# Performance work log

Hardware: AMD Instinct MI355X
Metric: run time of the kernel (lower is better)

The kernel has to match this reference:

```python
import math
import jax, jax.numpy as jnp
from jax import lax
import numpy as np

D_MODEL = 1024
BATCH = 2
SEQ = 8192
DEPTH = 2

GRID_W = 64
CTX_LEN = 256
SSM_WIDTH = 3 * D_MODEL // 8
SSM_GROUP = 16
SSM_GROUPS = SSM_WIDTH // SSM_GROUP
SSM_STATE = 64
FNET_WIDTH = D_MODEL // 4
FNET_GROUPS = 4
FNET_GROUP = FNET_WIDTH // FNET_GROUPS
HEAD_DIM = 64
NA_WIDTH = 3 * D_MODEL // 8
NA_HEADS = NA_WIDTH // HEAD_DIM
IN_WIDTH = SSM_WIDTH + FNET_WIDTH + 3 * NA_WIDTH
NA_ROWS_MAX = 8
NA_COLS = 16
RPB_ROWS = 2 * NA_ROWS_MAX - 1
RPB_COLS = 2 * NA_COLS - 1
ROPE_BASE = 10000.0
D_FF = -(-8 * D_MODEL // (3 * 256)) * 256
EPS = 1e-6


def rmsnorm(x, g):
    x32 = x.astype(jnp.float32)
    y = x32 * lax.rsqrt(jnp.mean(x32 * x32, axis=-1, keepdims=True) + EPS)
    return (y * g.astype(jnp.float32)).astype(x.dtype)


def modulate(x, shift, scale):
    return x * (1 + scale) + shift


def axial_rope(x, row, col):
    half = HEAD_DIM // 2
    quarter = half // 2
    freqs = ROPE_BASE ** (-jnp.arange(quarter, dtype=jnp.float32) / quarter)

    def rot(xs, pos):
        ang = pos.astype(jnp.float32)[:, None] * freqs
        cos = jnp.cos(ang)[None, :, None, :]
        sin = jnp.sin(ang)[None, :, None, :]
        x1, x2 = xs[..., :quarter], xs[..., quarter:]
        return jnp.concatenate([x1 * cos - x2 * sin, x2 * cos + x1 * sin], axis=-1)

    x32 = x.astype(jnp.float32)
    return jnp.concatenate([rot(x32[..., :half], row), rot(x32[..., half:], col)], axis=-1).astype(x.dtype)


def ssm_discretise(a_re, a_im, log_dt, b_re, b_im):
    lam = lax.complex(a_re.astype(jnp.float32), a_im.astype(jnp.float32))
    dt = jnp.exp(log_dt.astype(jnp.float32))[:, None]
    lam_bar = jnp.exp(lam * dt)
    bmat = lax.complex(b_re.astype(jnp.float32), b_im.astype(jnp.float32))
    b_bar = ((lam_bar - 1) / lam)[..., None] * bmat
    return lam_bar, b_bar


def ssm_scan(lam_bar, bu, h0, reverse):
    if h0 is not None:
        edge = -1 if reverse else 0
        bu = bu.at[:, edge].add(lam_bar * h0)
    a = jnp.broadcast_to(lam_bar, bu.shape)

    def combine(e1, e2):
        a1, b1 = e1
        a2, b2 = e2
        return a1 * a2, a2 * b1 + b2

    _, h = lax.associative_scan(combine, (a, bu), axis=1, reverse=reverse)
    return h


def s5_mixer(u, uc, a_re, a_im, log_dt, b_re, b_im, c_re, c_im, d_skip, w_glu, need_ctx_out):
    B, L, _ = u.shape
    Lc = uc.shape[1]
    u32 = u.astype(jnp.float32)
    uc32 = uc.astype(jnp.float32)
    ug = u32.reshape(B, L, SSM_GROUPS, SSM_GROUP).astype(jnp.complex64)
    ucg = uc32.reshape(B, Lc, SSM_GROUPS, SSM_GROUP).astype(jnp.complex64)
    dsk = d_skip.astype(jnp.float32)
    y = u32 * dsk
    yc = uc32 * dsk if need_ctx_out else None
    for direction in range(2):
        rev = direction == 1
        lam_bar, b_bar = ssm_discretise(a_re[direction], a_im[direction], log_dt[direction],
                                        b_re[direction], b_im[direction])
        cmat = lax.complex(c_re[direction].astype(jnp.float32), c_im[direction].astype(jnp.float32))
        hc = ssm_scan(lam_bar, jnp.einsum('gph,blgh->blgp', b_bar, ucg), None, rev)
        h0 = hc[:, 0] if rev else hc[:, -1]
        h = ssm_scan(lam_bar, jnp.einsum('gph,blgh->blgp', b_bar, ug), h0, rev)
        y = y + jnp.einsum('ghp,blgp->blgh', cmat, h).real.reshape(B, L, SSM_WIDTH)
        if need_ctx_out:
            yc = yc + jnp.einsum('ghp,blgp->blgh', cmat, hc).real.reshape(B, Lc, SSM_WIDTH)

    def glu(z):
        z = jax.nn.gelu(z).astype(u.dtype)
        return z * jax.nn.sigmoid(z @ w_glu)

    return glu(y), (glu(yc) if need_ctx_out else None)


def fnet_mixer(f, w_fourier):
    B, L, _ = f.shape
    fg = f.astype(jnp.float32).reshape(B, L, FNET_GROUPS, FNET_GROUP)
    mixed = jnp.fft.fft2(fg, axes=(1, 3), norm="ortho").real.reshape(B, L, FNET_WIDTH)
    return mixed.astype(f.dtype) @ w_fourier


def na_latent(q, k, v, kc, vc, rpb):
    B, L, H, d = q.shape
    R = L // GRID_W
    wr = min(NA_ROWS_MAX, R)
    nwin = wr * NA_COLS
    qg = q.reshape(B, R, GRID_W, H, d)
    kg = k.reshape(B, R, GRID_W, H, d)
    vg = v.reshape(B, R, GRID_W, H, d)
    cols = jnp.arange(GRID_W)
    col_start = jnp.clip(cols - NA_COLS // 2, 0, GRID_W - NA_COLS)
    col_idx = col_start[:, None] + jnp.arange(NA_COLS)
    dc = col_idx - cols[:, None] + (NA_COLS - 1)
    scale = d ** -0.5

    def row_block(args):
        r, q_row = args
        rs = jnp.clip(r - wr // 2, 0, R - wr)
        k_rows = lax.dynamic_slice_in_dim(kg, rs, wr, axis=1)
        v_rows = lax.dynamic_slice_in_dim(vg, rs, wr, axis=1)
        k_win = k_rows[:, :, col_idx]
        v_win = v_rows[:, :, col_idx]
        dr = rs + jnp.arange(wr) - r + (NA_ROWS_MAX - 1)
        bias = rpb[:, dr[:, None, None], dc[None]]
        bias = jnp.transpose(bias, (0, 2, 1, 3)).astype(jnp.float32)
        s_win = jnp.einsum('bqhd,bwqkhd->bhqwk', q_row, k_win).astype(jnp.float32) * scale + bias[None]
        s_win = s_win.reshape(B, H, GRID_W, nwin)
        s_ctx = jnp.einsum('bqhd,bchd->bhqc', q_row, kc).astype(jnp.float32) * scale
        p = jax.nn.softmax(jnp.concatenate([s_win, s_ctx], axis=-1), axis=-1).astype(q.dtype)
        p_win = p[..., :nwin].reshape(B, H, GRID_W, wr, NA_COLS)
        p_ctx = p[..., nwin:]
        return (jnp.einsum('bhqwk,bwqkhd->bqhd', p_win, v_win)
                + jnp.einsum('bhqc,bchd->bqhd', p_ctx, vc))

    o = lax.map(row_block, (jnp.arange(R), jnp.moveaxis(qg, 1, 0)))
    return jnp.moveaxis(o, 0, 1).reshape(B, L, H * d)


def na_context(qc, kc, vc):
    B, Lc, H, d = qc.shape
    s = jnp.einsum('bqhd,bkhd->bhqk', qc, kc).astype(jnp.float32) * d ** -0.5
    p = jax.nn.softmax(s, axis=-1).astype(qc.dtype)
    return jnp.einsum('bhqk,bkhd->bqhd', p, vc).reshape(B, Lc, H * d)


def swiglu(h, w_gate, w_up, w_down):
    return (jax.nn.silu(h @ w_gate) * (h @ w_up)) @ w_down


def trunk_layer(x, xc, c, c_ctx, row, col, w_mod, b_mod, g_pre_mix, g_post_mix, w_in,
                ssm_a_re, ssm_a_im, ssm_log_dt, ssm_b_re, ssm_b_im, ssm_c_re, ssm_c_im, ssm_d, w_glu,
                w_fourier, na_rpb, w_out, g_pre_ffn, g_post_ffn, w_ffn_gate, w_ffn_up, w_ffn_down, last):
    B, L, _ = x.shape
    Lc = xc.shape[1]
    mod = (jax.nn.silu(c) @ w_mod + b_mod)[:, None, :]
    mod_c = jax.nn.silu(c_ctx) @ w_mod + b_mod
    sh1, sc1, g1, sh2, sc2, g2 = jnp.split(mod, 6, axis=-1)
    sh1c, sc1c, g1c, sh2c, sc2c, g2c = jnp.split(mod_c, 6, axis=-1)

    h = modulate(rmsnorm(x, g_pre_mix), sh1, sc1) @ w_in
    hc = modulate(rmsnorm(xc, g_pre_mix), sh1c, sc1c) @ w_in
    splits = list(np.cumsum([SSM_WIDTH, FNET_WIDTH, NA_WIDTH, NA_WIDTH]))
    u, f, q, k, v = jnp.split(h, splits, axis=-1)
    uc, fc, qc, kc, vc = jnp.split(hc, splits, axis=-1)

    y_ssm, yc_ssm = s5_mixer(u, uc, ssm_a_re, ssm_a_im, ssm_log_dt, ssm_b_re, ssm_b_im,
                             ssm_c_re, ssm_c_im, ssm_d, w_glu, not last)
    y_fft = fnet_mixer(f, w_fourier)
    q = axial_rope(q.reshape(B, L, NA_HEADS, HEAD_DIM), row, col)
    k = axial_rope(k.reshape(B, L, NA_HEADS, HEAD_DIM), row, col)
    v = v.reshape(B, L, NA_HEADS, HEAD_DIM)
    kc = kc.reshape(B, Lc, NA_HEADS, HEAD_DIM)
    vc = vc.reshape(B, Lc, NA_HEADS, HEAD_DIM)
    y_na = na_latent(q, k, v, kc, vc, na_rpb)
    o = jnp.concatenate([y_ssm, y_fft, y_na], axis=-1) @ w_out
    x = x + g1 * rmsnorm(o, g_post_mix)
    if not last:
        y_fft_c = fnet_mixer(fc, w_fourier)
        y_na_c = na_context(qc.reshape(B, Lc, NA_HEADS, HEAD_DIM), kc, vc)
        oc = jnp.concatenate([yc_ssm, y_fft_c, y_na_c], axis=-1) @ w_out
        xc = xc + g1c * rmsnorm(oc, g_post_mix)

    x = x + g2 * rmsnorm(swiglu(modulate(rmsnorm(x, g_pre_ffn), sh2, sc2), w_ffn_gate, w_ffn_up, w_ffn_down), g_post_ffn)
    if not last:
        xc = xc + g2c * rmsnorm(swiglu(modulate(rmsnorm(xc, g_pre_ffn), sh2c, sc2c), w_ffn_gate, w_ffn_up, w_ffn_down), g_post_ffn)
    else:
        xc = None
    return x, xc


def setup_inputs(seed: int = 0) -> dict:
    key = jax.random.key(seed)
    ks = jax.random.split(key, 26)
    f32 = jnp.float32

    def nrm(k, shape, scale):
        return jax.random.normal(k, shape, f32) * scale

    G, P, Hc = SSM_GROUPS, SSM_STATE, SSM_GROUP
    n_idx = jnp.arange(P, dtype=f32)
    return {
        "x": nrm(ks[0], (BATCH, SEQ, D_MODEL), 1.0),
        "c": nrm(ks[1], (BATCH, D_MODEL), 1.0),
        "ctx": nrm(ks[2], (BATCH, CTX_LEN, D_MODEL), 1.0),
        "c_ctx": nrm(ks[3], (D_MODEL,), 1.0),
        "w_mod": nrm(ks[4], (DEPTH, D_MODEL, 6 * D_MODEL), D_MODEL ** -0.5),
        "b_mod": nrm(ks[5], (DEPTH, 6 * D_MODEL), 0.01),
        "g_pre_mix": 1.0 + nrm(ks[6], (DEPTH, D_MODEL), 0.1),
        "g_post_mix": 1.0 + nrm(ks[7], (DEPTH, D_MODEL), 0.1),
        "w_in": nrm(ks[8], (DEPTH, D_MODEL, IN_WIDTH), D_MODEL ** -0.5),
        "ssm_a_re": -0.5 + nrm(ks[9], (DEPTH, 2, G, P), 0.01),
        "ssm_a_im": math.pi * n_idx + nrm(ks[10], (DEPTH, 2, G, P), 0.01),
        "ssm_log_dt": jax.random.uniform(ks[11], (DEPTH, 2, G), f32, math.log(1e-3), math.log(1e-1)),
        "ssm_b_re": nrm(ks[12], (DEPTH, 2, G, P, Hc), (2 * Hc) ** -0.5),
        "ssm_b_im": nrm(ks[13], (DEPTH, 2, G, P, Hc), (2 * Hc) ** -0.5),
        "ssm_c_re": nrm(ks[14], (DEPTH, 2, G, Hc, P), (2 * P) ** -0.5),
        "ssm_c_im": nrm(ks[15], (DEPTH, 2, G, Hc, P), (2 * P) ** -0.5),
        "ssm_d": nrm(ks[16], (DEPTH, SSM_WIDTH), 1.0),
        "w_glu": nrm(ks[17], (DEPTH, SSM_WIDTH, SSM_WIDTH), SSM_WIDTH ** -0.5),
        "w_fourier": nrm(ks[18], (DEPTH, FNET_WIDTH, FNET_WIDTH), FNET_WIDTH ** -0.5),
        "na_rpb": nrm(ks[19], (DEPTH, NA_HEADS, RPB_ROWS, RPB_COLS), 0.02),
        "w_out": nrm(ks[20], (DEPTH, D_MODEL, D_MODEL), D_MODEL ** -0.5),
        "g_pre_ffn": 1.0 + nrm(ks[21], (DEPTH, D_MODEL), 0.1),
        "g_post_ffn": 1.0 + nrm(ks[22], (DEPTH, D_MODEL), 0.1),
        "w_ffn_gate": nrm(ks[23], (DEPTH, D_MODEL, D_FF), D_MODEL ** -0.5),
        "w_ffn_up": nrm(ks[24], (DEPTH, D_MODEL, D_FF), D_MODEL ** -0.5),
        "w_ffn_down": nrm(ks[25], (DEPTH, D_FF, D_MODEL), D_FF ** -0.5),
    }


def reference(x, c, ctx, c_ctx, w_mod, b_mod, g_pre_mix, g_post_mix, w_in,
              ssm_a_re, ssm_a_im, ssm_log_dt, ssm_b_re, ssm_b_im, ssm_c_re, ssm_c_im, ssm_d, w_glu,
              w_fourier, na_rpb, w_out, g_pre_ffn, g_post_ffn, w_ffn_gate, w_ffn_up, w_ffn_down):
    L = x.shape[1]
    t = jnp.arange(L)
    row = t // GRID_W
    col = t % GRID_W
# ... rest of the reference not shown
```

## Files before the change

### kernel.hip

```cpp
#include <hip/hip_runtime.h>
#include <hip/hip_bf16.h>
#include <hip/hip_cooperative_groups.h>
#include <cstdio>
#include <cstdint>
namespace cg = cooperative_groups;

#ifndef MK_MULTI
#define MK_MULTI 0
#endif

typedef __attribute__((ext_vector_type(8))) short bf16x8;
typedef __attribute__((ext_vector_type(4))) float f32x4;
typedef __attribute__((ext_vector_type(16))) float f32x16;
typedef unsigned short u16;
typedef __attribute__((ext_vector_type(4))) unsigned u32x4;

#define DEV __device__ __forceinline__


constexpr int DM = 1024, SEQ = 8192, LCX = 256;
constexpr int NLAT = 2 * SEQ, NCTX = 2 * LCX, MR = NLAT + NCTX;
constexpr int INW = 1792, DFF = 2816;
constexpr int TCH = 32, NCH = MR / TCH;
constexpr int NPH = 22;
// ... 42 lines not shown
  float* out;
  char* ws;
  DEV u16* wt_in() const { return (u16*)(ws + O_wt_in); }
  DEV u16* wt_out() const { return (u16*)(ws + O_wt_out); }
  DEV u16* wt_glu() const { return (u16*)(ws + O_wt_glu); }
  DEV u16* wt_gu() const { return (u16*)(ws + O_wt_gu); }
  DEV u16* wt_dn() const { return (u16*)(ws + O_wt_dn); }
  DEV u16* A_out() const { return (u16*)(ws + O_A_out); }
  DEV u16* A_end() const { return (u16*)(ws + O_A_end); }
  DEV u16* D128() const { return (u16*)(ws + O_D128); }
  DEV u16* D256() const { return (u16*)(ws + O_D256); }
  DEV u16* Tmat() const { return (u16*)(ws + O_Tmat); }
  DEV u16* MWt() const { return (u16*)(ws + O_MWt); }
  DEV u16* abuf() const { return (u16*)(ws + O_abuf); }
  DEV u16* UB() const { return (u16*)(ws + O_UB); }
  DEV u16* fbuf() const { return (u16*)(ws + O_fbuf); }
  DEV u16* qbuf() const { return (u16*)(ws + O_qbuf); }
  DEV u16* kbuf() const { return (u16*)(ws + O_kbuf); }
  DEV u16* vT() const { return (u16*)(ws + O_vT); }
  DEV u16* vTc() const { return (u16*)(ws + O_vTc); }
  DEV u16* zbuf() const { return (u16*)(ws + O_zbuf); }
  DEV u16* A1() const { return (u16*)(ws + O_A1); }
  DEV u16* Gbuf() const { return (u16*)(ws + O_Gbuf); }
  DEV u16* ycat() const { return (u16*)(ws + O_ycat); }
  DEV u16* obuf() const { return (u16*)(ws + O_obuf); }
  DEV u16* hidden() const { return (u16*)(ws + O_hidden); }
  DEV float* lamT() const { return (float*)(ws + O_lamT); }
  DEV float* mod() const { return (float*)(ws + O_mod); }
  DEV float* xctx() const { return (float*)(ws + O_xctx); }
  DEV float* E() const { return (float*)(ws + O_E); }
  DEV float* Ktau() const { return (float*)(ws + O_Ktau); }
};

DEV int g_tid() { int t = threadIdx.x; asm volatile("" : "+v"(t)); return t; }
DEV u16 f2bf(float f) { unsigned u = __float_as_uint(f); u += 0x7fffu + ((u >> 16) & 1u); return (u16)(u >> 16); }
DEV float bf2f(u16 h) { return __uint_as_float(((unsigned)h) << 16); }
DEV unsigned pack2(float a, float b) { return (unsigned)f2bf(a) | ((unsigned)f2bf(b) << 16); }
DEV void store_bf4(u16* p, float a, float b, float c, float d) { uint2 v; v.x = pack2(a, b); v.y = pack2(c, d); *(uint2*)p = v; }
DEV float wave_sum(float v) {
#pragma unroll
  for (int o = 32; o >= 1; o >>= 1) v += __shfl_xor(v, o);
  return v;
}
DEV float hw_sin_rev(float r) { return __builtin_amdgcn_sinf(r); }
DEV float hw_cos_rev(float r) { return __builtin_amdgcn_cosf(r); }

template <int BMODE, class Epi>
DEV void gemm_tile(const u16* A, int lda, const u16* B, int ldb, int K, int n0, int m0, int mmax, char* smem,
                   const Epi& epi) {
  const int tid = g_tid(), lane = tid & 63, w = tid >> 6;
  const int wn = w & 1, wm = w >> 1;
  f32x16 acc[2][2];
#pragma unroll
  for (int i = 0; i < 2; ++i)
#pragma unroll
    for (int j = 0; j < 2; ++j)
#pragma unroll
      for (int r = 0; r < 16; ++r) acc[i][j][r] = 0.f;
#define GT_GL1(S, I, K0)                                                                                  \
  {                                                                                                        \
    const int id = tid + 256 * (I);                                                                        \
    const int r = id >> 3, ch = id & 7;                                                                    \
    S##a##I = *(const u32x4*)(A + (size_t)(n0 + r) * lda + (K0) + ch * 8);                                 \
    if (BMODE == 0) {                                                                                      \
      int m = m0 + r;                                                                                      \
      m = m < mmax ? m : mmax - 1;                                                                         \
// ... 160 lines not shown
  BIG_MFMA(h)
  bf16x8 fa0, fa1, fa2, fa3, fb0, fb1, fb2, fb3, ha0, ha1, ha2, ha3, hb0, hb1, hb2, hb3;
  fb2 = fb3 = hb2 = hb3 = bf16x8{0, 0, 0, 0, 0, 0, 0, 0};
  const int nk = K >> 5;
  const int klast = K - 32;
  BIG_GLOAD(p, 0)
  BIG_GLOAD(q, 32)
  BIG_SSTORE(p, 0)
  __syncthreads();
  for (int kt = 0; kt < nk; kt += 2) {
    {
      int k0 = (kt + 2) << 5;
      k0 = k0 > klast ? klast : k0;
      BIG_GLOAD(p, k0)
    }
    BIG_COMPUTE(0)
    BIG_SSTORE(q, 1)
    __syncthreads();
    {
      int k0 = (kt + 3) << 5;
      k0 = k0 > klast ? klast : k0;
      BIG_GLOAD(q, k0)
    }
    BIG_COMPUTE(1)
    BIG_SSTORE(p, 0)
    __syncthreads();
  }
  epi(acc, n0 + wn * 128, m0 + wm * 32 * NJ, lane);
}


template <int NJ, class Epi>
DEV void big_gemm_phase(const u16* A, int lda, const u16* B, int ldb, int K, int NF, int G, int bid, int nblk, char* smem,
                        const Epi& epi) {
  constexpr int TT = 64 * NJ;
  const int NT = MR / TT;
  if (nblk == 256) {
    const int xcd = bid & 7, slot = bid >> 3;
    const int rem = NT % 8;
    const int TPX = NT / 8 + (xcd < rem ? 1 : 0);
    const int t0 = xcd * (NT / 8) + (xcd < rem ? xcd : rem);
    for (int j = slot; j < NF * TPX; j += 32) {
      int f = (j / (G * TPX)) * G + j % G;
      int t = t0 + (j / G) % TPX;
      gemm_big<NJ>(A, lda, B, ldb, K, f * 256, t * TT, smem, epi);
    }
  } else {
    for (int job = bid; job < NF * NT; job += nblk) gemm_big<NJ>(A, lda, B, ldb, K, (job % NF) * 256, (job / NF) * TT, smem, epi);
  }
}

template <int NI, int NJ, class F>
DEV void for_quads(f32x16 (&acc)[NI][NJ], int nW, int mW, int lane, F f) {
#pragma unroll
  for (int i = 0; i < NI; ++i)
#pragma unroll
    for (int j = 0; j < NJ; ++j)
#pragma unroll
      for (int q = 0; q < 4; ++q) {
        int nf = nW + i * 32 + 8 * q + 4 * (lane >> 5);
        int m = mW + j * 32 + (lane & 31);
        f(nf, m, acc[i][j][4 * q], acc[i][j][4 * q + 1], acc[i][j][4 * q + 2], acc[i][j][4 * q + 3]);
      }
}

struct EpiInproj {
  const Params& P;
  template <int NI, int NJ>
  DEV void operator()(f32x16 (&acc)[NI][NJ], int nW, int mW, int lane) const {
    const int hi = lane >> 5;
#pragma unroll
    for (int i = 0; i < NI; ++i) {
      const int nt = nW + i * 32;
#pragma unroll
      for (int j = 0; j < NJ; ++j) {
// ... 230 lines not shown

constexpr int PREP_TR = 2852;
constexpr int PREP_KF = 24 * 63;
constexpr int PREP_WC = 24 * 2 * 32;
constexpr int PREP_WE = 24 * 2 * 8;
constexpr int PREP_MW = 64;
constexpr int PREP_N = PREP_TR + PREP_KF + PREP_WC + PREP_WE + PREP_MW;
constexpr int EXPAND_N = 24 * 32;

DEV void prep_job(const Params& P, int layer, int job, char* smem) {
  const int tid = g_tid();
  if (job < PREP_TR) {
    int j = job;
    if (j < 448) { transpose_tile(P.w_in + (size_t)layer * DM * INW, DM, INW, P.wt_in(), 0, j / 28, j % 28, smem); return; }
    j -= 448;
    if (j < 256) { transpose_tile(P.w_out + (size_t)layer * DM * DM, DM, DM, P.wt_out(), 0, j / 16, j % 16, smem); return; }
    j -= 256;
    if (j < 36) { transpose_tile(P.w_glu + (size_t)layer * 384 * 384, 384, 384, P.wt_glu(), 0, j / 6, j % 6, smem); return; }
    j -= 36;
    if (j < 704) { transpose_tile(P.w_gate + (size_t)layer * DM * DFF, DM, DFF, P.wt_gu(), 1, j / 44, j % 44, smem); return; }
    j -= 704;
    if (j < 704) { transpose_tile(P.w_up + (size_t)layer * DM * DFF, DM, DFF, P.wt_gu(), 2, j / 44, j % 44, smem); return; }
    j -= 704;
    transpose_tile(P.w_down + (size_t)layer * DFF * DM, DFF, DM, P.wt_dn(), 0, j / 16, j % 16, smem);
    return;
  }
  job -= PREP_TR;
  float* sf = (float*)smem;
  if (job < PREP_KF) {
    const int g = job / 63, delta = job % 63 - 31;
    const int ad = delta < 0 ? -delta : delta;
    float* sQ = sf;
    float* sCQ = sf + 256;
    if (tid < 128) {
      int dir = tid >> 6, p = tid & 63;
      int ix = ((layer * 2 + dir) * 24 + g) * 64 + p;
      float are = P.a_re[ix], aim = P.a_im[ix], dt = expf(P.log_dt[(layer * 2 + dir) * 24 + g]);
      float pr, pi, fr, fi;
      lam_pow(are, aim, dt, ad, pr, pi);
      zoh_factor(are, aim, dt, fr, fi);
      sQ[(dir * 64 + p) * 2 + 0] = pr * fr - pi * fi;
      sQ[(dir * 64 + p) * 2 + 1] = pr * fi + pi * fr;
    }
    __syncthreads();
#pragma unroll
    for (int i = 0; i < 8; ++i) {
      int e = tid + 256 * i;
      int dir = e >> 10, h = (e >> 6) & 15, p = e & 63;
      size_t ci = ((size_t)(((layer * 2 + dir) * 24 + g) * 16 + h)) * 64 + p;
      float cr = P.c_re[ci], cim = P.c_im[ci];
      float qr = sQ[(dir * 64 + p) * 2], qi = sQ[(dir * 64 + p) * 2 + 1];
      sCQ[e * 2 + 0] = cr * qr - cim * qi;
      sCQ[e * 2 + 1] = cr * qi + cim * qr;
    }
    __syncthreads();
    const int h = tid >> 4, hp = tid & 15;
    float val = 0.f;
#pragma unroll
    for (int dir = 0; dir < 2; ++dir) {
      bool need = dir == 0 ? (delta >= 0) : (delta <= 0);
      if (need) {
        const float* br = P.b_re + ((size_t)(((layer * 2 + dir) * 24 + g) * 64)) * 16 + hp;
        const float* bi = P.b_im + ((size_t)(((layer * 2 + dir) * 24 + g) * 64)) * 16 + hp;
        const float* cq = sCQ + ((dir * 16 + h) * 64) * 2;
#pragma unroll 16
        for (int p = 0; p < 64; ++p) val += cq[p * 2] * br[p * 16] - cq[p * 2 + 1] * bi[p * 16];
      }
    }
    if (delta == 0 && h == hp) val += P.ssm_d[layer * 384 + g * 16 + h];
    P.Ktau()[(size_t)job * 256 + tid] = val;
    __syncthreads();
    return;
  }
  job -= PREP_KF;
  if (job < PREP_WC) {
    const int j = job & 31, dir = (job >> 5) & 1, g = job >> 6;
    float* sP = sf;
    if (tid < 64) {
      int p = tid;
      int ix = ((layer * 2 + dir) * 24 + g) * 64 + p;
      float are = P.a_re[ix], aim = P.a_im[ix], dt = expf(P.log_dt[(layer * 2 + dir) * 24 + g]);
      float pr, pi;
      lam_pow(are, aim, dt, dir == 0 ? j + 1 : 32 - j, pr, pi);
      sP[p * 2] = pr;
      sP[p * 2 + 1] = pi;
      if (j == 0) {
        float tr, ti;
        lam_pow(are, aim, dt, 32, tr, ti);
        P.lamT()[((dir * 24 + g) * 64 + p) * 2] = tr;
        P.lamT()[((dir * 24 + g) * 64 + p) * 2 + 1] = ti;
      }
    }
    __syncthreads();
#pragma unroll
    for (int i = 0; i < 8; ++i) {
      int e = tid + 256 * i;
// ... 21 lines not shown
      zoh_factor(are, aim, dt, fr, fi);
      sP[(jj * 64 + p) * 2] = pr * fr - pi * fi;
      sP[(jj * 64 + p) * 2 + 1] = pr * fi + pi * fr;
    }
    __syncthreads();
    {
      const int prow = tid >> 1, half = tid & 1, p = prow >> 1, ri = prow & 1;
      const size_t bbase = ((size_t)(((layer * 2 + dir) * 24 + g) * 64 + p)) * 16;
      u16* dst = P.A_end() + ((size_t)(g * 256 + dir * 128 + prow)) * 512 + jq * 64 + half * 32;
#pragma unroll
      for (int q = 0; q < 2; ++q) {
        int jj = half * 2 + q;
        float pr = sP[(jj * 64 + p) * 2], pi = sP[(jj * 64 + p) * 2 + 1];
        unsigned pk[8];
#pragma unroll
        for (int h2 = 0; h2 < 8; ++h2) {
          float b0r = P.b_re[bbase + 2 * h2], b0i = P.b_im[bbase + 2 * h2];
          float b1r = P.b_re[bbase + 2 * h2 + 1], b1i = P.b_im[bbase + 2 * h2 + 1];
          float v0 = ri == 0 ? (pr * b0r - pi * b0i) : (pr * b0i + pi * b0r);
          float v1 = ri == 0 ? (pr * b1r - pi * b1i) : (pr * b1i + pi * b1r);
          pk[h2] = pack2(v0, v1);
        }
        *(uint4*)(dst + q * 16) = make_uint4(pk[0], pk[1], pk[2], pk[3]);
        *(uint4*)(dst + q * 16 + 8) = make_uint4(pk[4], pk[5], pk[6], pk[7]);
      }
    }
    __syncthreads();
    return;
  }
  job -= PREP_WE;
  {
    const int nb = job & 7, g = (job >> 3) & 3, ri = job >> 5;
    const float* wf = P.w_fourier + (size_t)layer * 256 * 256;
    const int n = nb * 32 + (tid >> 3), jg = tid & 7;
    unsigned pk[4];
#pragma unroll
    for (int jp = 0; jp < 4; ++jp) {
      float sum2[2];
#pragma unroll
      for (int q = 0; q < 2; ++q) {
        int j = jg * 8 + jp * 2 + q;
        float sum = 0.f;
        for (int m = 0; m < 64; ++m) {
          float fr = (float)((m * j) & 63) * (1.f / 64.f);
          float tr = ri ? hw_sin_rev(fr) : hw_cos_rev(fr);
          sum += tr * wf[(size_t)(g * 64 + m) * 256 + n];
        }
        sum2[q] = sum;
      }
      pk[jp] = pack2(sum2[0], sum2[1]);
    }
    *(uint4*)(P.MWt() + (size_t)n * 512 + ri * 256 + g * 64 + jg * 8) = make_uint4(pk[0], pk[1], pk[2], pk[3]);
  }
}

DEV void expand_job(const Params& P, int job) {
  const int tid = g_tid();
  const int g = job >> 5, t = job & 31;
  const int h = tid >> 4, cgp = tid & 15;
  u16* dst = P.A_out() + ((size_t)(g * 512 + t * 16 + h)) * 768 + cgp * 32;
#pragma unroll
  for (int q = 0; q < 2; ++q) {
    int sidx = cgp * 2 + q;
    int dI = t - sidx + 31;
    const float4* src = (const float4*)(P.Ktau() + ((size_t)(g * 63 + dI)) * 256 + h * 16);
    float4 a = src[0], b = src[1], c = src[2], d = src[3];
    *(uint4*)(dst + q * 16) = make_uint4(pack2(a.x, a.y), pack2(a.z, a.w), pack2(b.x, b.y), pack2(b.z, b.w));
    *(uint4*)(dst + q * 16 + 8) = make_uint4(pack2(c.x, c.y), pack2(c.z, c.w), pack2(d.x, d.y), pack2(d.z, d.w));
  }
}

constexpr int CONST_MOD = 384, CONST_D128 = 16, CONST_D256 = 64, CONST_T = 1024;
constexpr int CONST_N = CONST_MOD + CONST_D128 + CONST_D256 + CONST_T;

DEV void const_job(const Params& P, int job, char* smem) {
  const int tid = g_tid();
  if (job < CONST_MOD) {
    const int layer = job / 192, cb = job % 192;
    float* sv = (float*)smem;
    float* red = sv + 3 * 1024;
    for (int i = tid; i < 3 * 1024; i += 256) {
      int v = i >> 10, k = i & 1023;
      float cv = v < 2 ? P.c[v * 1024 + k] : P.c_ctx[k];
      sv[i] = cv / (1.f + __expf(-cv));
    }
// ... 247 lines not shown
#pragma unroll
      for (int i = 0; i < 4; ++i) {
        p[t * 4 + i] = __expf(s[t][i] - mnew);
        psum += p[t * 4 + i];
      }
    lrun = lrun * alpha + psum;
    bf16x8 pf;
#pragma unroll
    for (int e = 0; e < 8; ++e) pf[e] = (short)f2bf(p[e]);
#pragma unroll
    for (int d = 0; d < 4; ++d) o[d] *= alpha;
    pvmma(o[0], x.v0a, x.v0b, pf);
    pvmma(o[1], x.v1a, x.v1b, pf);
    pvmma(o[2], x.v2a, x.v2b, pf);
    pvmma(o[3], x.v3a, x.v3b, pf);
  };
  KV ka, kb2;
  loadkv(ka, 0);
  for (int kb = 0; kb < nblk; kb += 2) {
    loadkv(kb2, kb + 1);
    step(ka, kb);
    loadkv(ka, kb + 2);
    step(kb2, kb + 1);
  }
  float l = lrun + __shfl_xor(lrun, 16);
  l += __shfl_xor(l, 32);
  const float inv = 1.f / l;
#pragma unroll
  for (int d = 0; d < 4; ++d)
    store_bf4(P.ycat() + (size_t)mq * DM + 640 + h * 64 + d * 16 + g * 4, o[d][0] * inv, o[d][1] * inv, o[d][2] * inv,
              o[d][3] * inv);
}

DEV void carry_wave(const Params& P, int wjob, int lane) {
  const int pg = wjob & 7;
  int combo = wjob >> 3;
  const int g = combo % 24;
  combo /= 24;
  const int dir = combo & 1, b = combo >> 1;
  const int p = pg * 8 + (lane & 7), seg = lane >> 3;
  const float lr = P.lamT()[((dir * 24 + g) * 64 + p) * 2], li = P.lamT()[((dir * 24 + g) * 64 + p) * 2 + 1];
  auto chunk_of = [&](int n) {
    if (n < 8) return 512 + b * 8 + (dir ? 7 - n : n);
    int c = n - 8;
    return b * 256 + (dir ? 255 - c : c);
  };
  float cr = 0.f, ci = 0.f;
#pragma unroll 1
  for (int bt = 0; bt < 3; ++bt) {
    float2 e[11];
#pragma unroll
    for (int i = 0; i < 11; ++i) {
      size_t row = (size_t)(g * NCH + chunk_of(seg * 33 + bt * 11 + i));
      e[i] = *(const float2*)(P.E() + row * 256 + dir * 128 + p * 2);
    }
#pragma unroll
    for (int i = 0; i < 11; ++i) {
      float nr = lr * cr - li * ci + e[i].x, ni = lr * ci + li * cr + e[i].y;
      cr = nr;
      ci = ni;
    }
  }
  float sr = lr, si = li;
#pragma unroll
  for (int k = 0; k < 5; ++k) {
    float t = sr * sr - si * si;
// ... 2 lines not shown
  }
  const float l33r = sr * lr - si * li, l33i = sr * li + si * lr;
  float stR = 0.f, stI = 0.f;
#pragma unroll
  for (int k = 1; k < 8; ++k) {
    int src = (lane - 8) & 63;
    float pr_ = __shfl(stR, src), pi_ = __shfl(stI, src), er = __shfl(cr, src), ei = __shfl(ci, src);
    if (seg == k) {
      stR = l33r * pr_ - l33i * pi_ + er;
      stI = l33r * pi_ + l33i * pr_ + ei;
    }
  }
  cr = stR;
  ci = stI;
#pragma unroll 1
  for (int bt = 0; bt < 3; ++bt) {
    float2 e[11];
#pragma unroll
    for (int i = 0; i < 11; ++i) {
      size_t row = (size_t)(g * NCH + chunk_of(seg * 33 + bt * 11 + i));
      e[i] = *(const float2*)(P.E() + row * 256 + dir * 128 + p * 2);
    }
#pragma unroll
    for (int i = 0; i < 11; ++i) {
      size_t row = (size_t)(g * NCH + chunk_of(seg * 33 + bt * 11 + i));
      *(unsigned*)(P.UB() + row * 768 + 512 + dir * 128 + p * 2) = pack2(cr, ci);
      float nr = lr * cr - li * ci + e[i].x, ni = lr * ci + li * cr + e[i].y;
      cr = nr;
      ci = ni;
    }
  }
}

DEV void run_phase(const Params& P, int ph, int bid, int nblk, char* smem) {
  const int lane = g_tid() & 63, w = g_tid() >> 6;
  if (ph == 0) {
    for (int job = bid; job < CONST_N + PREP_N; job += nblk) {
      if (job < CONST_N) const_job(P, job, smem);
      else prep_job(P, 0, job - CONST_N, smem);
    }
    return;
  }
  if (ph == 1) {
    for (int job = bid; job < MR / 16 + EXPAND_N; job += nblk) {
      if (job < MR / 16) rowop(P, 0, 0, (job * 4 + w) * NR, lane);
      else expand_job(P, job - MR / 16);
    }
    return;
  }
  const int layer = (ph - 2) / 10, sub = (ph - 2) % 10;
  switch (sub) {
    case 0: {
      EpiInproj epi{P};
      big_gemm_phase<2>(P.wt_in(), DM, P.abuf(), DM, DM, 7, 7, bid, nblk, smem, epi);
      if (layer == 1)
        for (int job = bid; job < EXPAND_N; job += nblk) expand_job(P, job);
    } break;
    case 1: {
      const int J0 = 1536, J1 = J0 + 48, J2 = J1 + 240, J3 = J2 + 512, J4 = J3 + 16;
      for (int job = bid; job < J4; job += nblk) {
        if (job < J0) {
          int r = job & 127, bh = job >> 7;
          attn_wave(P, layer, false, bh / 6, bh % 6, r, w, lane);
        } else if (job < J1) {
          int j = job - J0;
          int qb = j & 3, bh = j >> 2;
          attn_wave(P, layer, true, bh / 6, bh % 6, 0, qb * 4 + w, lane);
        } else if (job < J2) {
          int j = job - J1;
          int g = j / 10, t = j % 10;
          EpiSsmEnd epi{P.E() + (size_t)g * NCH * 256};
          gemm_tile<0>(P.A_end() + (size_t)g * 256 * 512, 512, P.UB() + (size_t)g * NCH * 768, 768, 512, (t & 1) * 128,
                           (t >> 1) * 128, NCH, smem, epi);
        } else if (job < J3) {
          int j = job - J2;
          int b = j >> 8, t = j & 255;
          EpiFnetA epi{P.A1() + (size_t)b * 128 * 128 * 256};
          gemm_tile<1>(P.D128(), 128, P.fbuf() + (size_t)b * SEQ * 256, 64 * 256, 128, (t & 1) * 128, (t >> 1) * 128,
                          64 * 256, smem, epi);
        } else {
          int j = job - J3;
          int b = j >> 3, t = j & 7;
          EpiFnetCtx epi{P.Gbuf() + (size_t)(NLAT + b * LCX) * 512};
          gemm_tile<1>(P.D256(), 256, P.fbuf() + (size_t)(NLAT + b * LCX) * 256, 256, 256, (t & 3) * 128, (t >> 2) * 128,
                          256, smem, epi);
        }
      }
    } break;
    case 2: {
      for (int job = bid; job < 192; job += nblk) carry_wave(P, job * 4 + w, lane);
    } break;
    case 3: {
      for (int job = bid; job < 480 + 512; job += nblk) {
        if (job < 480) {
          int g = job / 20, t = job % 20;
          EpiSsmOut epi{P.zbuf(), g};
          gemm_tile<0>(P.A_out() + (size_t)g * 512 * 768, 768, P.UB() + (size_t)g * NCH * 768, 768, 768, (t & 3) * 128,
                       (t >> 2) * 128, NCH, smem, epi);
        } else {
          int j = job - 480;
          int bk = j >> 1, t = j & 1;
          int k1 = bk & 127, b = bk >> 7;
          EpiFnetC epi{P.Gbuf() + (size_t)(b * SEQ + k1) * 512};
          gemm_tile<1>(P.Tmat() + (size_t)k1 * 128 * 128, 128, P.A1() + (size_t)bk * 128 * 256, 256, 128, 0, t * 128, 256,
                       smem, epi);
        }
      }
    } break;
    case 4: {
      for (int job = bid; job < 396 + 264; job += nblk) {
        if (job < 396) {
          EpiGlu epi{P.zbuf(), P.ycat()};
          gemm_tile<2>(P.wt_glu(), 384, P.zbuf(), 384, 384, (job % 3) * 128, (job / 3) * 128, MR, smem, epi);
        } else {
          int j = job - 396;
          EpiStoreBf epi{P.ycat(), DM, 384};
          gemm_tile<0>(P.MWt(), 512, P.Gbuf(), 512, 512, (j & 1) * 128, (j >> 1) * 128, MR, smem, epi);
        }
      }
    } break;
    case 5: {
      EpiStoreBf epi{P.obuf(), DM, 0};
      big_gemm_phase<3>(P.wt_out(), DM, P.ycat(), DM, DM, 4, 4, bid, nblk, smem, epi);
    } break;
    case 6: {
      for (int job = bid; job < MR / 16; job += nblk) rowop(P, 1, layer, (job * 4 + w) * NR, lane);
    } break;
    case 7: {
      EpiGateUp epi{P.hidden()};
      big_gemm_phase<3>(P.wt_gu(), DM, P.abuf(), DM, DM, 22, 2, bid, nblk, smem, epi);
    } break;
    case 8: {
      EpiStoreBf epi{P.obuf(), DM, 0};
      big_gemm_phase<3>(P.wt_dn(), DFF, P.hidden(), DFF, DFF, 4, 4, bid, nblk, smem, epi);
    } break;
    case 9: {
      const int nrow = MR / 16;
      const int total = nrow + (layer == 0 ? PREP_N : 0);
      for (int job = bid; job < total; job += nblk) {
        if (job < nrow) rowop(P, 2, layer, (job * 4 + w) * NR, lane);
        else prep_job(P, 1, job - nrow, smem);
      }
    } break;
  }
}

#if MK_MULTI
__global__ void __launch_bounds__(256, 2) phase_kernel(Params P, int ph) {
  __shared__ __attribute__((aligned(16))) char smem[65536];
  run_phase(P, ph, blockIdx.x, gridDim.x, smem);
}
#else
#define XB_XCNT(j) (64 * (j))
#define XB_XSUB(j) (1024 + 64 * (j))
#define XB_XGEN(j) (2048 + 64 * (j))
#define XB_TOP 3072
#define XB_TOPGEN 3136
#define XB_WORDS 3200
DEV unsigned xb_ld(unsigned* p) { return __hip_atomic_load(p, __ATOMIC_RELAXED, __HIP_MEMORY_SCOPE_AGENT); }
DEV unsigned xb_add(unsigned* p, unsigned v) { return __hip_atomic_fetch_add(p, v, __ATOMIC_RELAXED, __HIP_MEMORY_SCOPE_AGENT); }

DEV void grid_barrier(unsigned* bar, unsigned k, unsigned xcc, unsigned nloc, unsigned nx) {
  asm volatile("s_waitcnt vmcnt(0)" ::: "memory");
  __syncthreads();
  if (threadIdx.x == 0) {
    const unsigned old = xb_add(&bar[XB_XSUB(xcc)], 1u);
    if (old + 1u == k * nloc) {
      __builtin_amdgcn_fence(__ATOMIC_RELEASE, "agent");
      asm volatile("s_waitcnt vmcnt(0)" ::: "memory");
      const unsigned og = xb_add(&bar[XB_TOP], 1u);
      if (og + 1u == k * nx) xb_add(&bar[XB_TOPGEN], 1u);
      else
        while (xb_ld(&bar[XB_TOPGEN]) < k) __builtin_amdgcn_s_sleep(4);
      __builtin_amdgcn_fence(__ATOMIC_ACQUIRE, "agent");
      xb_add(&bar[XB_XGEN(xcc)], 1u);
      asm volatile("s_waitcnt vmcnt(0)" ::: "memory");
    } else {
      while (xb_ld(&bar[XB_XGEN(xcc)]) < k) __builtin_amdgcn_s_sleep(8);
      __builtin_amdgcn_fence(__ATOMIC_ACQUIRE, "agent");
      asm volatile("s_waitcnt vmcnt(0)" ::: "memory");
    }
  }
  __syncthreads();
}

__global__ void __launch_bounds__(256) fwd_megakernel(Params P, unsigned* bar) {
  __shared__ __attribute__((aligned(16))) char smem[65536];
  cg::grid_group grid = cg::this_grid();
  const unsigned xcc = (unsigned)__builtin_amdgcn_s_getreg((3 << 11) | 20) & 0xFu;
  if (threadIdx.x == 0) xb_add(&bar[XB_XCNT(xcc)], 1u);
  __threadfence();
  grid.sync();
  unsigned nloc = 0, nx = 0;
#pragma unroll
  for (unsigned j = 0; j < 16; ++j) {
    const unsigned c = xb_ld(&bar[XB_XCNT(j)]);
    nx += c > 0u ? 1u : 0u;
    nloc = j == xcc ? c : nloc;
  }
  nloc = __builtin_amdgcn_readfirstlane(nloc);
  nx = __builtin_amdgcn_readfirstlane(nx);
  unsigned round = 0;
  for (int ph = 0; ph < NPH; ++ph) {
    int bid = blockIdx.x;
    asm volatile("" : "+s"(bid));
    run_phase(P, ph, bid, gridDim.x, smem);
#ifdef PROBE_DUP
    {
      const int sub = ph < 2 ? 10 + ph : (ph - 2) % 10;
      if ((PROBE_DUP >> sub) & 1) {
        grid_barrier(bar, ++round, xcc, nloc, nx);
        asm volatile("" : "+s"(bid));
        run_phase(P, ph, bid, gridDim.x, smem);
      }
    }
#endif
    if (ph + 1 < NPH) grid_barrier(bar, ++round, xcc, nloc, nx);
  }
}
#endif

extern "C" void kernel_launch(void* const* d_in, const int* in_sizes, int n_in, void* d_out, int out_size, void* d_ws,
                              size_t ws_size, hipStream_t stream) {
  Params p{};
  const float* const* in = (const float* const*)d_in;
  p.x = in[0]; p.c = in[1]; p.ctx = in[2]; p.c_ctx = in[3]; p.w_mod = in[4]; p.b_mod = in[5];
  p.g_pre_mix = in[6]; p.g_post_mix = in[7]; p.w_in = in[8]; p.a_re = in[9]; p.a_im = in[10]; p.log_dt = in[11];
  p.b_re = in[12]; p.b_im = in[13]; p.c_re = in[14]; p.c_im = in[15]; p.ssm_d = in[16]; p.w_glu = in[17];
  p.w_fourier = in[18]; p.rpb = in[19]; p.w_out = in[20]; p.g_pre_ffn = in[21]; p.g_post_ffn = in[22];
  p.w_gate = in[23]; p.w_up = in[24]; p.w_down = in[25];
  p.out = (float*)d_out;
  p.ws = (char*)d_ws;
  if (WS_NEED > ws_size) {
    fprintf(stderr, "workspace too small: need %zu have %zu\n", (size_t)WS_NEED, ws_size);
    return;
  }
  unsigned* bar = (unsigned*)(p.ws + O_bar);
#if MK_MULTI
  for (int ph = 0; ph < NPH; ++ph) phase_kernel<<<dim3(1024), dim3(256), 0, stream>>>(p, ph);
#else
  static int grid_blocks = 0;
  if (!grid_blocks) {
    int dev = 0, cus = 0, per_cu = 0;
    hipGetDevice(&dev);
    hipDeviceGetAttribute(&cus, hipDeviceAttributeMultiprocessorCount, dev);
    hipOccupancyMaxActiveBlocksPerMultiprocessor(&per_cu, fwd_megakernel, 256, 0);
// ... 10 lines not shown
```

Before: 2.579 ms.

## Map GEMM tiles by measured XCD rank, pair attention rows, stage prep data in LDS

GEMM tile scheduling now uses each block's actual XCD ordinal and its rank within that XCD, read at kernel start, in place of assuming bid&7 with a fixed 256-block grid. This keeps L2 reuse per XCD under any grid size or placement. Neighbourhood attention processes two query rows per wave, sharing K/V loads across their overlapping windows and halving the job count. The prep jobs for the SSM kernel and the Fourier matrix stage B and W in shared memory and use a twiddle table, replacing repeated global loads and per-element sin/cos calls; this adds extra syncthreads and register pressure.

Result: faster. 2.382 ms (-7.6%).

```diff
diff --git a/kernel.hip b/kernel.hip
--- a/kernel.hip
+++ b/kernel.hip
@@ -98,6 +98,7 @@
   DEV float* Ktau() const { return (float*)(ws + O_Ktau); }
 };
 
+struct XcdMap { int ord, nx, rank, nloc; };
 DEV int g_tid() { int t = threadIdx.x; asm volatile("" : "+v"(t)); return t; }
 DEV u16 f2bf(float f) { unsigned u = __float_as_uint(f); u += 0x7fffu + ((u >> 16) & 1u); return (u16)(u >> 16); }
 DEV float bf2f(u16 h) { return __uint_as_float(((unsigned)h) << 16); }
@@ -324,15 +325,15 @@
 
 template <int NJ, class Epi>
 DEV void big_gemm_phase(const u16* A, int lda, const u16* B, int ldb, int K, int NF, int G, int bid, int nblk, char* smem,
-                        const Epi& epi) {
+                        const Epi& epi, const XcdMap& xm) {
   constexpr int TT = 64 * NJ;
   const int NT = MR / TT;
-  if (nblk == 256) {
-    const int xcd = bid & 7, slot = bid >> 3;
-    const int rem = NT % 8;
-    const int TPX = NT / 8 + (xcd < rem ? 1 : 0);
-    const int t0 = xcd * (NT / 8) + (xcd < rem ? xcd : rem);
-    for (int j = slot; j < NF * TPX; j += 32) {
+  if (xm.nx > 0) {
+    const int xcd = xm.ord, slot = xm.rank;
+    const int rem = NT % xm.nx;
+    const int TPX = NT / xm.nx + (xcd < rem ? 1 : 0);
+    const int t0 = xcd * (NT / xm.nx) + (xcd < rem ? xcd : rem);
+    for (int j = slot; j < NF * TPX; j += xm.nloc) {
       int f = (j / (G * TPX)) * G + j % G;
       int t = t0 + (j / G) % TPX;
       gemm_big<NJ>(A, lda, B, ldb, K, f * 256, t * TT, smem, epi);
@@ -629,6 +630,12 @@
     const int ad = delta < 0 ? -delta : delta;
     float* sQ = sf;
     float* sCQ = sf + 256;
+    float* sB = sf + 256 + 4096;
+#pragma unroll
+    for (int i = 0; i < 4; ++i) {
+      const float* src = ((i & 1) ? P.b_im : P.b_re) + ((size_t)(((layer * 2 + (i >> 1)) * 24 + g) * 64)) * 16;
+      *(float4*)(sB + i * 1024 + tid * 4) = *(const float4*)(src + tid * 4);
+    }
     if (tid < 128) {
       int dir = tid >> 6, p = tid & 63;
       int ix = ((layer * 2 + dir) * 24 + g) * 64 + p;
@@ -657,8 +664,8 @@
     for (int dir = 0; dir < 2; ++dir) {
       bool need = dir == 0 ? (delta >= 0) : (delta <= 0);
       if (need) {
-        const float* br = P.b_re + ((size_t)(((layer * 2 + dir) * 24 + g) * 64)) * 16 + hp;
-        const float* bi = P.b_im + ((size_t)(((layer * 2 + dir) * 24 + g) * 64)) * 16 + hp;
+        const float* br = sB + (dir * 2) * 1024 + hp;
+        const float* bi = sB + (dir * 2 + 1) * 1024 + hp;
         const float* cq = sCQ + ((dir * 16 + h) * 64) * 2;
 #pragma unroll 16
         for (int p = 0; p < 64; ++p) val += cq[p * 2] * br[p * 16] - cq[p * 2 + 1] * bi[p * 16];
@@ -746,7 +753,20 @@
   {
     const int nb = job & 7, g = (job >> 3) & 3, ri = job >> 5;
     const float* wf = P.w_fourier + (size_t)layer * 256 * 256;
-    const int n = nb * 32 + (tid >> 3), jg = tid & 7;
+    float* sW = sf;
+    float* sT = sf + 2048;
+#pragma unroll
+    for (int i = 0; i < 2; ++i) {
+      int e = tid + 256 * i;
+      *(float4*)(sW + e * 4) = *(const float4*)(wf + (size_t)(g * 64 + (e >> 3)) * 256 + nb * 32 + (e & 7) * 4);
+    }
+    if (tid < 64) {
+      float fr = (float)tid * (1.f / 64.f);
+      sT[tid] = ri ? hw_sin_rev(fr) : hw_cos_rev(fr);
+    }
+    __syncthreads();
+    const int nl = tid >> 3, jg = tid & 7;
+    const int n = nb * 32 + nl;
     unsigned pk[4];
 #pragma unroll
     for (int jp = 0; jp < 4; ++jp) {
@@ -755,16 +775,14 @@
       for (int q = 0; q < 2; ++q) {
         int j = jg * 8 + jp * 2 + q;
         float sum = 0.f;
-        for (int m = 0; m < 64; ++m) {
-          float fr = (float)((m * j) & 63) * (1.f / 64.f);
-          float tr = ri ? hw_sin_rev(fr) : hw_cos_rev(fr);
-          sum += tr * wf[(size_t)(g * 64 + m) * 256 + n];
-        }
+#pragma unroll 8
+        for (int m = 0; m < 64; ++m) sum += sT[(m * j) & 63] * sW[m * 32 + nl];
         sum2[q] = sum;
       }
       pk[jp] = pack2(sum2[0], sum2[1]);
     }
     *(uint4*)(P.MWt() + (size_t)n * 512 + ri * 256 + g * 64 + jg * 8) = make_uint4(pk[0], pk[1], pk[2], pk[3]);
+    __syncthreads();
   }
 }
 
@@ -1078,6 +1096,154 @@
               o[d][3] * inv);
 }
 
+DEV void attn_wave2(const Params& P, int layer, int b, int h, int r, int cgp, int lane) {
+  const int qi = lane & 15, g = lane >> 4;
+  const int c = cgp * 16 + qi;
+  int cs = c - 8;
+  cs = cs < 0 ? 0 : (cs > 48 ? 48 : cs);
+  const int cb = cgp == 0 ? 0 : (cgp == 1 ? 8 : (cgp == 2 ? 24 : 32));
+  int rsA = r - 4, rsB = r - 3;
+  rsA = rsA < 0 ? 0 : (rsA > 120 ? 120 : rsA);
+  rsB = rsB < 0 ? 0 : (rsB > 120 ? 120 : rsB);
+  const int nwin = rsB - rsA + 8, nb = nwin + 8;
+  const int mqA = b * SEQ + r * 64 + c, mqB = mqA + 64;
+  const u16* qpA = P.qbuf() + (size_t)mqA * 384 + h * 64 + g * 8;
+  const u16* qpB = qpA + 64 * 384;
+  const bf16x8 qA0 = *(const bf16x8*)qpA, qA1 = *(const bf16x8*)(qpA + 32);
+  const bf16x8 qB0 = *(const bf16x8*)qpB, qB1 = *(const bf16x8*)(qpB + 32);
+  f32x4 oA[4], oB[4];
+#pragma unroll
+  for (int d = 0; d < 4; ++d) oA[d] = oB[d] = f32x4{0.f, 0.f, 0.f, 0.f};
+  float mA = -1e30f, lA = 0.f, mB = -1e30f, lB = 0.f;
+  const float* rp = P.rpb + (size_t)(layer * 6 + h) * 465;
+  struct KV {
+    bf16x8 k00, k01, k10, k11;
+    uint2 v0a, v0b, v1a, v1b, v2a, v2b, v3a, v3b;
+  };
+  auto loadkv = [&](KV& x, int idx) {
+    idx = idx < nb ? idx : nb - 1;
+    size_t krow0;
+    const u16* vbase;
+    int vld;
+    if (idx < nwin) {
+      int tok0 = (rsA + idx) * 64 + cb;
+      krow0 = (size_t)b * SEQ + tok0;
+      vbase = P.vT() + ((size_t)(b * 384 + h * 64)) * SEQ + tok0;
+      vld = SEQ;
+    } else {
+      int kc = (idx - nwin) * 32;
+      krow0 = (size_t)NLAT + b * LCX + kc;
+      vbase = P.vTc() + ((size_t)(b * 384 + h * 64)) * LCX + kc;
+      vld = LCX;
+    }
+    const u16* kp0 = P.kbuf() + (krow0 + qi) * 384 + h * 64 + g * 8;
+    const u16* kp1 = kp0 + 16 * 384;
+    x.k00 = *(const bf16x8*)kp0;
+    x.k01 = *(const bf16x8*)(kp0 + 32);
+    x.k10 = *(const bf16x8*)kp1;
+    x.k11 = *(const bf16x8*)(kp1 + 32);
+    const u16* vp = vbase + (size_t)qi * vld + g * 4;
+    x.v0a = *(const uint2*)vp;
+    x.v0b = *(const uint2*)(vp + 16);
+    x.v1a = *(const uint2*)(vp + (size_t)16 * vld);
+    x.v1b = *(const uint2*)(vp + (size_t)16 * vld + 16);
+    x.v2a = *(const uint2*)(vp + (size_t)32 * vld);
+    x.v2b = *(const uint2*)(vp + (size_t)32 * vld + 16);
+    x.v3a = *(const uint2*)(vp + (size_t)48 * vld);
+    x.v3b = *(const uint2*)(vp + (size_t)48 * vld + 16);
+  };
+  auto pvmma = [&](f32x4& od, uint2 va, uint2 vb, bf16x8 pf) {
+    union { uint4 u; bf16x8 v; } cv;
+    cv.u = make_uint4(va.x, va.y, vb.x, vb.y);
+    od = __builtin_amdgcn_mfma_f32_16x16x32_bf16(cv.v, pf, od, 0, 0, 0);
+  };
+  auto update = [&](const KV& x, f32x4 (&o)[4], float& mrun, float& lrun, bf16x8 q0, bf16x8 q1, int dr) {
+    f32x4 s[2];
+    {
+      f32x4 z = {0.f, 0.f, 0.f, 0.f};
+      z = __builtin_amdgcn_mfma_f32_16x16x32_bf16(x.k00, q0, z, 0, 0, 0);
+      s[0] = __builtin_amdgcn_mfma_f32_16x16x32_bf16(x.k01, q1, z, 0, 0, 0);
+      f32x4 z2 = {0.f, 0.f, 0.f, 0.f};
+      z2 = __builtin_amdgcn_mfma_f32_16x16x32_bf16(x.k10, q0, z2, 0, 0, 0);
+      s[1] = __builtin_amdgcn_mfma_f32_16x16x32_bf16(x.k11, q1, z2, 0, 0, 0);
+    }
+    if (dr >= 0) {
+#pragma unroll
+      for (int t = 0; t < 2; ++t)
+#pragma unroll
+        for (int i = 0; i < 4; ++i) {
+          int keycol = cb + t * 16 + g * 4 + i;
+          bool valid = keycol >= cs && keycol < cs + 16;
+          int dc = keycol - c + 15;
+          dc = dc < 0 ? 0 : (dc > 30 ? 30 : dc);
+          float bias = rp[dr * 31 + dc];
+          s[t][i] = valid ? s[t][i] + bias : -1e30f;
+        }
+    }
+    float mx = fmaxf(fmaxf(fmaxf(s[0][0], s[0][1]), fmaxf(s[0][2], s[0][3])),
+                     fmaxf(fmaxf(s[1][0], s[1][1]), fmaxf(s[1][2], s[1][3])));
+    mx = fmaxf(mx, __shfl_xor(mx, 16));
+    mx = fmaxf(mx, __shfl_xor(mx, 32));
+    const float mnew = fmaxf(mrun, mx);
+    const float alpha = __expf(mrun - mnew);
+    mrun = mnew;
+    float p[8], psum = 0.f;
+#pragma unroll
+    for (int t = 0; t < 2; ++t)
+#pragma unroll
+      for (int i = 0; i < 4; ++i) {
+        p[t * 4 + i] = __expf(s[t][i] - mnew);
+        psum += p[t * 4 + i];
+      }
+    lrun = lrun * alpha + psum;
+    bf16x8 pf;
+#pragma unroll
+    for (int e = 0; e < 8; ++e) pf[e] = (short)f2bf(p[e]);
+#pragma unroll
+    for (int d = 0; d < 4; ++d) o[d] *= alpha;
+    pvmma(o[0], x.v0a, x.v0b, pf);
+    pvmma(o[1], x.v1a, x.v1b, pf);
+    pvmma(o[2], x.v2a, x.v2b, pf);
+    pvmma(o[3], x.v3a, x.v3b, pf);
+  };
+  auto step = [&](const KV& x, int idx) {
+    if (idx < nwin) {
+      const int kr = rsA + idx;
+      if (kr < rsA + 8) update(x, oA, mA, lA, qA0, qA1, kr - r + 7);
+      if (kr >= rsB) update(x, oB, mB, lB, qB0, qB1, kr - (r + 1) + 7);
+    } else {
+      update(x, oA, mA, lA, qA0, qA1, -1);
+      update(x, oB, mB, lB, qB0, qB1, -1);
+    }
+  };
+  KV ka, kb2;
+  loadkv(ka, 0);
+  for (int idx = 0; idx < nb; idx += 2) {
+    loadkv(kb2, idx + 1);
+    step(ka, idx);
+    loadkv(ka, idx + 2);
+    if (idx + 1 < nb) step(kb2, idx + 1);
+  }
+  {
+    float l = lA + __shfl_xor(lA, 16);
+    l += __shfl_xor(l, 32);
+    const float inv = 1.f / l;
+#pragma unroll
+    for (int d = 0; d < 4; ++d)
+      store_bf4(P.ycat() + (size_t)mqA * DM + 640 + h * 64 + d * 16 + g * 4, oA[d][0] * inv, oA[d][1] * inv,
+                oA[d][2] * inv, oA[d][3] * inv);
+  }
+  {
+    float l = lB + __shfl_xor(lB, 16);
+    l += __shfl_xor(l, 32);
+    const float inv = 1.f / l;
+#pragma unroll
+    for (int d = 0; d < 4; ++d)
+      store_bf4(P.ycat() + (size_t)mqB * DM + 640 + h * 64 + d * 16 + g * 4, oB[d][0] * inv, oB[d][1] * inv,
+                oB[d][2] * inv, oB[d][3] * inv);
+  }
+}
+
 DEV void carry_wave(const Params& P, int wjob, int lane) {
   const int pg = wjob & 7;
   int combo = wjob >> 3;
@@ -1146,7 +1312,7 @@
   }
 }
 
-DEV void run_phase(const Params& P, int ph, int bid, int nblk, char* smem) {
+DEV void run_phase(const Params& P, int ph, int bid, int nblk, char* smem, const XcdMap& xm) {
   const int lane = g_tid() & 63, w = g_tid() >> 6;
   if (ph == 0) {
     for (int job = bid; job < CONST_N + PREP_N; job += nblk) {
@@ -1166,16 +1332,16 @@
   switch (sub) {
     case 0: {
       EpiInproj epi{P};
-      big_gemm_phase<2>(P.wt_in(), DM, P.abuf(), DM, DM, 7, 7, bid, nblk, smem, epi);
+      big_gemm_phase<2>(P.wt_in(), DM, P.abuf(), DM, DM, 7, 7, bid, nblk, smem, epi, xm);
       if (layer == 1)
         for (int job = bid; job < EXPAND_N; job += nblk) expand_job(P, job);
     } break;
     case 1: {
-      const int J0 = 1536, J1 = J0 + 48, J2 = J1 + 240, J3 = J2 + 512, J4 = J3 + 16;
+      const int J0 = 768, J1 = J0 + 48, J2 = J1 + 240, J3 = J2 + 512, J4 = J3 + 16;
       for (int job = bid; job < J4; job += nblk) {
         if (job < J0) {
-          int r = job & 127, bh = job >> 7;
-          attn_wave(P, layer, false, bh / 6, bh % 6, r, w, lane);
+          int rp2 = job & 63, bh = job >> 6;
+          attn_wave2(P, layer, bh / 6, bh % 6, rp2 * 2, w, lane);
         } else if (job < J1) {
           int j = job - J0;
           int qb = j & 3, bh = j >> 2;
@@ -1235,18 +1401,18 @@
     } break;
     case 5: {
       EpiStoreBf epi{P.obuf(), DM, 0};
-      big_gemm_phase<3>(P.wt_out(), DM, P.ycat(), DM, DM, 4, 4, bid, nblk, smem, epi);
+      big_gemm_phase<3>(P.wt_out(), DM, P.ycat(), DM, DM, 4, 4, bid, nblk, smem, epi, xm);
     } break;
     case 6: {
       for (int job = bid; job < MR / 16; job += nblk) rowop(P, 1, layer, (job * 4 + w) * NR, lane);
     } break;
     case 7: {
       EpiGateUp epi{P.hidden()};
-      big_gemm_phase<3>(P.wt_gu(), DM, P.abuf(), DM, DM, 22, 2, bid, nblk, smem, epi);
+      big_gemm_phase<3>(P.wt_gu(), DM, P.abuf(), DM, DM, 22, 2, bid, nblk, smem, epi, xm);
     } break;
     case 8: {
       EpiStoreBf epi{P.obuf(), DM, 0};
-      big_gemm_phase<3>(P.wt_dn(), DFF, P.hidden(), DFF, DFF, 4, 4, bid, nblk, smem, epi);
+      big_gemm_phase<3>(P.wt_dn(), DFF, P.hidden(), DFF, DFF, 4, 4, bid, nblk, smem, epi, xm);
     } break;
     case 9: {
       const int nrow = MR / 16;
@@ -1262,7 +1428,8 @@
 #if MK_MULTI
 __global__ void __launch_bounds__(256, 2) phase_kernel(Params P, int ph) {
   __shared__ __attribute__((aligned(16))) char smem[65536];
-  run_phase(P, ph, blockIdx.x, gridDim.x, smem);
+  XcdMap xm{0, 0, 0, 0};
+  run_phase(P, ph, blockIdx.x, gridDim.x, smem, xm);
 }
 #else
 #define XB_XCNT(j) (64 * (j))
@@ -1302,30 +1469,36 @@
   __shared__ __attribute__((aligned(16))) char smem[65536];
   cg::grid_group grid = cg::this_grid();
   const unsigned xcc = (unsigned)__builtin_amdgcn_s_getreg((3 << 11) | 20) & 0xFu;
-  if (threadIdx.x == 0) xb_add(&bar[XB_XCNT(xcc)], 1u);
+  unsigned* s_rank = (unsigned*)smem;
+  if (threadIdx.x == 0) *s_rank = xb_add(&bar[XB_XCNT(xcc)], 1u);
   __threadfence();
   grid.sync();
-  unsigned nloc = 0, nx = 0;
+  const unsigned rank = __builtin_amdgcn_readfirstlane(*s_rank);
+  __syncthreads();
+  unsigned nloc = 0, nx = 0, ord = 0;
 #pragma unroll
   for (unsigned j = 0; j < 16; ++j) {
     const unsigned c = xb_ld(&bar[XB_XCNT(j)]);
     nx += c > 0u ? 1u : 0u;
+    ord += (c > 0u && j < xcc) ? 1u : 0u;
     nloc = j == xcc ? c : nloc;
   }
   nloc = __builtin_amdgcn_readfirstlane(nloc);
   nx = __builtin_amdgcn_readfirstlane(nx);
+  ord = __builtin_amdgcn_readfirstlane(ord);
+  const XcdMap xm{(int)ord, (int)nx, (int)rank, (int)nloc};
   unsigned round = 0;
   for (int ph = 0; ph < NPH; ++ph) {
     int bid = blockIdx.x;
     asm volatile("" : "+s"(bid));
-    run_phase(P, ph, bid, gridDim.x, smem);
+    run_phase(P, ph, bid, gridDim.x, smem, xm);
 #ifdef PROBE_DUP
     {
       const int sub = ph < 2 ? 10 + ph : (ph - 2) % 10;
       if ((PROBE_DUP >> sub) & 1) {
         grid_barrier(bar, ++round, xcc, nloc, nx);
         asm volatile("" : "+s"(bid));
-        run_phase(P, ph, bid, gridDim.x, smem);
+        run_phase(P, ph, bid, gridDim.x, smem, xm);
       }
     }
 #endif
```
